# Kernel optimization log

Hardware: AMD Instinct MI355X
Metric: run time of the kernel (lower is better)

The kernel has to match this reference:

```python
"""Hybrid bidirectional encoder trunk (DEPTH layers) applied to two request groups with shared weights.

Per layer:
  mod = silu(c) @ w_ada + b_ada -> (shift1, scale1, gate1, shift2, scale2, gate2)      (adaLN)
  h   = rmsnorm(x) * (1 + scale1) + shift1
  z   = h @ w_in  -> [qA | kA | vA | qB | kB | vB | gateA | gateB]                    (one combined projection)
  A   = windowed GQA (+-128 tokens, QK-norm, ALiBi, per-head sink logit), banded 128-blocks
  B   = 2-D neighbourhood attention over the 64-wide token grid (QK-norm, per-head 2-D relative bias)
  m   = sigmoid(gateA) * (A @ w_br_a) + sigmoid(gateB) * (B @ w_br_b)
  x   = x + gate1 * (m @ w_out)
  h2  = rmsnorm(x) * (1 + scale2) + shift2
  x   = x + gate2 * (relu(h2 @ w_mlp1) ** 2 @ w_mlp2)
Inputs : x_prompt (BATCH, SEQ, D_MODEL), x_sample (DEC_BATCH, DEC_SEQ, D_MODEL),
         c_prompt (BATCH, D_MODEL), c_sample (DEC_BATCH, D_MODEL), weights stacked over DEPTH.
Outputs: (y_prompt (BATCH, SEQ, D_MODEL), y_sample (DEC_BATCH, DEC_SEQ, D_MODEL)).
"""
import jax, jax.numpy as jnp
from jax import lax

D_MODEL = 2048
BATCH = 16
SEQ = 2048
DEPTH = 2
DEC_BATCH = 4
DEC_SEQ = 4096

HEAD_DIM = 128
A_HEADS = D_MODEL // 256
A_KV_HEADS = A_HEADS // 4
A_WINDOW = 128
A_BLOCK = 128
B_HEADS = D_MODEL // 256
GRID_W = 64
NB_ROWS_MAX = 8
NB_COLS = 16
D_FF = 4 * D_MODEL
EPS = 1e-6
A_Q = A_HEADS * HEAD_DIM
A_KV = A_KV_HEADS * HEAD_DIM
B_W = B_HEADS * HEAD_DIM
IN_COLS = A_Q + 2 * A_KV + 3 * B_W + 2 * D_MODEL
NEG = -1e30


def _rms(x, g):
    xf = x.astype(jnp.float32)
    y = xf * lax.rsqrt(jnp.mean(xf * xf, axis=-1, keepdims=True) + EPS)
    return (y * g.astype(jnp.float32)).astype(x.dtype)


def _alibi_slopes(n_heads):
    return 2.0 ** (-8.0 * jnp.arange(1, n_heads + 1, dtype=jnp.float32) / n_heads)


def _window_gqa(q, k, v, sink):
    B, S, Hq, d = q.shape
    Hkv = k.shape[2]
    G = Hq // Hkv
    nb = S // A_BLOCK
    pad = ((0, 0), (A_BLOCK, A_BLOCK), (0, 0), (0, 0))
    kp = jnp.pad(k, pad).reshape(B, nb + 2, A_BLOCK, Hkv, d)
    vp = jnp.pad(v, pad).reshape(B, nb + 2, A_BLOCK, Hkv, d)
    kb = jnp.concatenate([kp[:, :-2], kp[:, 1:-1], kp[:, 2:]], axis=2)
    vb = jnp.concatenate([vp[:, :-2], vp[:, 1:-1], vp[:, 2:]], axis=2)
    qb = q.reshape(B, nb, A_BLOCK, Hkv, G, d)
    s = jnp.einsum('bnqhgd,bnshd->bnhgqs', qb, kb).astype(jnp.float32) * (d ** -0.5)
    i = jnp.arange(A_BLOCK)[:, None]
    j = jnp.arange(3 * A_BLOCK)[None, :]
    rel = A_BLOCK + i - j
    spos = jnp.arange(nb)[:, None] * A_BLOCK - A_BLOCK + jnp.arange(3 * A_BLOCK)[None, :]
    valid = (jnp.abs(rel) <= A_WINDOW)[None] & ((spos >= 0) & (spos < S))[:, None, :]
    slopes = _alibi_slopes(Hq).reshape(Hkv, G)
    alibi = -slopes[:, :, None, None] * jnp.abs(rel).astype(jnp.float32)[None, None]
    s = jnp.where(valid[None, :, None, None], s + alibi[None, None], NEG)
    sk = jnp.broadcast_to(sink.astype(jnp.float32).reshape(Hkv, G, 1, 1), s.shape[:-1] + (1,))
    p = jax.nn.softmax(jnp.concatenate([s, sk], axis=-1), axis=-1)[..., :-1]
    o = jnp.einsum('bnhgqs,bnshd->bnqhgd', p.astype(v.dtype), vb)
    return o.reshape(B, S, Hq * d)


def _neighbourhood_attn(q, k, v, rpb):
    B, S, H, d = q.shape
    rows = S // GRID_W
    kh = min(NB_ROWS_MAX, rows)
    r = jnp.arange(rows)
    r0 = jnp.clip(r - kh // 2, 0, rows - kh)
    row_idx = r0[:, None] + jnp.arange(kh)[None, :]
    c = jnp.arange(GRID_W)
    c0 = jnp.clip(c - NB_COLS // 2, 0, GRID_W - NB_COLS)
    col_ok = (c[None, :] >= c0[:, None]) & (c[None, :] < c0[:, None] + NB_COLS)
    qg = q.reshape(B, rows, GRID_W, H, d)
    kg = jnp.take(k.reshape(B, rows, GRID_W, H, d), row_idx, axis=1)
    vg = jnp.take(v.reshape(B, rows, GRID_W, H, d), row_idx, axis=1)
    s = jnp.einsum('brqhd,brjkhd->brhqjk', qg, kg).astype(jnp.float32) * (d ** -0.5)
    dr = row_idx - r[:, None] + (NB_ROWS_MAX - 1)
    dc = jnp.clip(c[None, :] - c[:, None], -(NB_COLS - 1), NB_COLS - 1) + (NB_COLS - 1)
    bias = rpb.astype(jnp.float32)[:, dr[:, None, :, None], dc[None, :, None, :]]
    s = s + jnp.transpose(bias, (1, 0, 2, 3, 4))[None]
    s = jnp.where(col_ok[None, None, None, :, None, :], s, NEG)
    p = jax.nn.softmax(s.reshape(B, rows, H, GRID_W, kh * GRID_W), axis=-1)
    p = p.reshape(B, rows, H, GRID_W, kh, GRID_W).astype(v.dtype)
    o = jnp.einsum('brhqjk,brjkhd->brqhd', p, vg)
    return o.reshape(B, S, H * d)


def _layer(x, c, w_ada, b_ada, ln1, ln2, w_in, qn_a, kn_a, qn_b, kn_b, sink_a, rpb_b,
           w_br_a, w_br_b, w_out, w_mlp1, w_mlp2):
    B, S, _ = x.shape
    mod = jax.nn.silu(c) @ w_ada + b_ada
    sh1, sc1, g1, sh2, sc2, g2 = jnp.split(mod[:, None, :], 6, axis=-1)
    h = _rms(x, ln1) * (1 + sc1) + sh1
    z = h @ w_in
    cuts = [A_Q, A_Q + A_KV, A_Q + 2 * A_KV, A_Q + 2 * A_KV + B_W,
            A_Q + 2 * A_KV + 2 * B_W, A_Q + 2 * A_KV + 3 * B_W,
            A_Q + 2 * A_KV + 3 * B_W + D_MODEL]
    qa, ka, va, qb, kb, vb, ga, gb = jnp.split(z, cuts, axis=-1)
    qa = _rms(qa.reshape(B, S, A_HEADS, HEAD_DIM), qn_a)
    ka = _rms(ka.reshape(B, S, A_KV_HEADS, HEAD_DIM), kn_a)
    va = va.reshape(B, S, A_KV_HEADS, HEAD_DIM)
    qb = _rms(qb.reshape(B, S, B_HEADS, HEAD_DIM), qn_b)
    kb = _rms(kb.reshape(B, S, B_HEADS, HEAD_DIM), kn_b)
    vb = vb.reshape(B, S, B_HEADS, HEAD_DIM)
    oa = _window_gqa(qa, ka, va, sink_a) @ w_br_a
    ob = _neighbourhood_attn(qb, kb, vb, rpb_b) @ w_br_b
    m = jax.nn.sigmoid(ga) * oa + jax.nn.sigmoid(gb) * ob
    x = x + g1 * (m @ w_out)
    h2 = _rms(x, ln2) * (1 + sc2) + sh2
    f = jnp.square(jax.nn.relu(h2 @ w_mlp1)) @ w_mlp2
    return x + g2 * f


def _trunk(x, c, w_ada, b_ada, ln1, ln2, w_in, qn_a, kn_a, qn_b, kn_b, sink_a, rpb_b,
           w_br_a, w_br_b, w_out, w_mlp1, w_mlp2):
    for l in range(DEPTH):
        x = _layer(x, c, w_ada[l], b_ada[l], ln1[l], ln2[l], w_in[l], qn_a[l], kn_a[l],
                   qn_b[l], kn_b[l], sink_a[l], rpb_b[l], w_br_a[l], w_br_b[l], w_out[l],
                   w_mlp1[l], w_mlp2[l])
    return x


def setup_inputs(seed: int = 0) -> dict:
    key = jax.random.key(seed)
    ks = jax.random.split(key, 24)
    f32 = jnp.float32

    def nrm(k, shape, scale):
        return jax.random.normal(k, shape, f32) * scale

    return {
        "x_prompt": nrm(ks[0], (BATCH, SEQ, D_MODEL), 1.0),
        "x_sample": nrm(ks[1], (DEC_BATCH, DEC_SEQ, D_MODEL), 1.0),
        "c_prompt": nrm(ks[2], (BATCH, D_MODEL), 1.0),
        "c_sample": nrm(ks[3], (DEC_BATCH, D_MODEL), 1.0),
        "w_ada": nrm(ks[4], (DEPTH, D_MODEL, 6 * D_MODEL), 0.5 * D_MODEL ** -0.5),
        "b_ada": nrm(ks[5], (DEPTH, 6 * D_MODEL), 0.02),
        "ln1": 1.0 + nrm(ks[6], (DEPTH, D_MODEL), 0.02),
        "ln2": 1.0 + nrm(ks[7], (DEPTH, D_MODEL), 0.02),
        "w_in": nrm(ks[8], (DEPTH, D_MODEL, IN_COLS), D_MODEL ** -0.5),
        "qn_a": 1.0 + nrm(ks[9], (DEPTH, HEAD_DIM), 0.02),
        "kn_a": 1.0 + nrm(ks[10], (DEPTH, HEAD_DIM), 0.02),
        "qn_b": 1.0 + nrm(ks[11], (DEPTH, HEAD_DIM), 0.02),
        "kn_b": 1.0 + nrm(ks[12], (DEPTH, HEAD_DIM), 0.02),
        "sink_a": nrm(ks[13], (DEPTH, A_HEADS), 0.5),
        "rpb_b": nrm(ks[14], (DEPTH, B_HEADS, 2 * NB_ROWS_MAX - 1, 2 * NB_COLS - 1), 0.1),
        "w_br_a": nrm(ks[15], (DEPTH, A_Q, D_MODEL), A_Q ** -0.5),
        "w_br_b": nrm(ks[16], (DEPTH, B_W, D_MODEL), B_W ** -0.5),
        "w_out": nrm(ks[17], (DEPTH, D_MODEL, D_MODEL), D_MODEL ** -0.5),
        "w_mlp1": nrm(ks[18], (DEPTH, D_MODEL, D_FF), D_MODEL ** -0.5),
        "w_mlp2": nrm(ks[19], (DEPTH, D_FF, D_MODEL), D_FF ** -0.5),
    }


def reference(x_prompt, x_sample, c_prompt, c_sample, w_ada, b_ada, ln1, ln2, w_in,
              qn_a, kn_a, qn_b, kn_b, sink_a, rpb_b, w_br_a, w_br_b, w_out, w_mlp1, w_mlp2):
    y_prompt = _trunk(x_prompt, c_prompt, w_ada, b_ada, ln1, ln2, w_in, qn_a, kn_a, qn_b, kn_b,
                      sink_a, rpb_b, w_br_a, w_br_b, w_out, w_mlp1, w_mlp2)
    y_sample = _trunk(x_sample, c_sample, w_ada, b_ada, ln1, ln2, w_in, qn_a, kn_a, qn_b, kn_b,
                      sink_a, rpb_b, w_br_a, w_br_b, w_out, w_mlp1, w_mlp2)
    return (y_prompt, y_sample)
```

## Files before the change

kernel.hip:

```cpp
#include <hip/hip_runtime.h>
#include <cstdio>
#include <cstdint>
namespace pg8 {
#define PG8_LAS __attribute__((address_space(3)))
typedef unsigned short bf16_t;
typedef short bf16x8 __attribute__((ext_vector_type(8)));
typedef float f32x4 __attribute__((ext_vector_type(4)));
typedef unsigned u32x4 __attribute__((ext_vector_type(4)));
constexpr int BM = 256, BK = 64, HALF = 128, HTB = HALF * BK * 2  , STAGE_BYTES = 8 * HTB, NXCD = 8, WGM = 8;

__host__ __device__ __forceinline__ int lds_byte(int r, int c) { const int st = (r >> 4) * 2 + (c >> 5), rr = r & 15, cc = c & 31, ob = rr * 64 + cc * 2; return st * 1024 + (ob ^ (((ob >> 9) & 1) << 5)); }
__host__ __device__ __forceinline__ void stage_rc(int b, int& R, int& C) { const int st = b / 1024, sb = b % 1024, swz = sb ^ (((sb >> 9) & 1) << 5); R = (st >> 1) * 16 + swz / 64; C = (st & 1) * 32 + (swz % 64) / 2; }
__host__ __device__ __forceinline__ int perm32(int rho) { const int n = rho >> 4, i = rho & 15; return 8 * (i >> 2) + 4 * n + (i & 3); }

struct Unit { int pm, pn; };
struct Gemm { const bf16_t* A; const bf16_t* Bt; int M, N, K, lda, ldb; };

struct StaticOrder {
    int nM, nN, nwg, G, c;
    __host__ __device__ void init(int M, int N, int G_, int c_) { nM = M / BM; nN = N / BM; nwg = nM * nN; G = G_; c = c_; }
    __host__ __device__ bool next(int i, Unit& u) const {
        const long L = (long)i * G + c; if (L >= nwg) return false;
        int wgid = (int)L; { const int q = nwg / NXCD, r = nwg % NXCD, xcd = wgid % NXCD, off = wgid / NXCD; wgid = (xcd < r ? xcd * (q + 1) : r * (q + 1) + (xcd - r) * q) + off; }
        const int nig = WGM * nN, gid = wgid / nig, fm = gid * WGM, gsz = (nM - fm) < WGM ? (nM - fm) : WGM;
// ... 95 lines not shown
        }
        if constexpr (ALIGN_EPI) { if (wr == 0) PG8_BAR; }
        if constexpr (!Epi::AFTER_DRAIN) { E(acc, cur, wr, wc, fr, fq); S.done(cur); }
        if (!has_next) break;
#pragma unroll
        for (int a = 0; a < 2; ++a)
#pragma unroll
            for (int b = 0; b < 2; ++b)
#pragma unroll
                for (int m = 0; m < 4; ++m)
#pragma unroll
                    for (int n = 0; n < 2; ++n) acc[a][b][m][n] = (f32x4){0.f, 0.f, 0.f, 0.f};
        cur = nxt; cA = nA; cB = nB; ++ui;
        if constexpr (ALIGN_EPI) { if (wr == 1) PG8_BAR; }
    }
    PG8_WAIT_V(0);
    if constexpr (!ALIGN_EPI) { if (wr == 0) PG8_BAR; }
    PG8_BAR;
    if constexpr (Epi::AFTER_DRAIN) { E.fused(acc, cur, wr, wc, fr, fq, lds, wid, lane); S.done(cur); }
#undef PG8_SA
#undef PG8_SB
#undef PG8_STAGE
#undef PG8_LDA
#undef PG8_LDB
#undef PG8_MMA
#undef PG8_WAIT_V
#undef PG8_WAIT_L
#undef PG8_BAR
#undef PG8_SCHED
}
}

namespace pg8 {
__device__ __forceinline__ float bf_lo(unsigned w) { return __uint_as_float(w << 16); }
__device__ __forceinline__ float bf_hi(unsigned w) { return __uint_as_float(w & 0xffff0000u); }
__device__ __forceinline__ float sigmoidf_fast(float g) { return __builtin_amdgcn_rcpf(1.0f + __builtin_amdgcn_exp2f(-1.4426950408889634f * g)); }

template <int ACT  > struct EpiStore {
    static constexpr bool PERM = true, AFTER_DRAIN = false;
    bf16_t* O; int ldc;
    __device__ __forceinline__ void operator()(const f32x4 (&acc)[2][2][4][2], const Unit& u, int wr, int wc, int fr, int fq) const {
        const int row0 = u.pm * BM + wr * 64 + fr, col0 = u.pn * BM + wc * 32 + 8 * fq;
#pragma unroll
        for (int ai = 0; ai < 2; ++ai)
#pragma unroll
            for (int m = 0; m < 4; ++m) { bf16_t* rowp = O + (size_t)(row0 + ai * HALF + m * 16) * ldc + col0;
#pragma unroll
                for (int bj = 0; bj < 2; ++bj) { f32x4 v0 = acc[ai][bj][m][0], v1 = acc[ai][bj][m][1];
                    if (ACT == 1) { const f32x4 z = (f32x4){0.f, 0.f, 0.f, 0.f}; v0 = __builtin_elementwise_max(v0, z); v1 = __builtin_elementwise_max(v1, z); v0 = v0 * v0; v1 = v1 * v1; }
                    u32x4 w; w.x = cvt_pk_bf16(v0[0], v0[1]); w.y = cvt_pk_bf16(v0[2], v0[3]); w.z = cvt_pk_bf16(v1[0], v1[1]); w.w = cvt_pk_bf16(v1[2], v1[3]);
                    *(u32x4*)(rowp + bj * HALF) = w; } }
    }
};
template <int MODE> struct EpiGate {
    static constexpr bool PERM = true, AFTER_DRAIN = false;
    const bf16_t* G; int ldg; const bf16_t* P; bf16_t* O; int ldo;
    __device__ __forceinline__ void operator()(const f32x4 (&acc)[2][2][4][2], const Unit& u, int wr, int wc, int fr, int fq) const {
        const int row0 = u.pm * BM + wr * 64 + fr, col0 = u.pn * BM + wc * 32 + 8 * fq;
#pragma unroll
        for (int ai = 0; ai < 2; ++ai)
#pragma unroll
            for (int m = 0; m < 4; ++m) { const size_t row = (size_t)(row0 + ai * HALF + m * 16);
#pragma unroll
                for (int bj = 0; bj < 2; ++bj) { const int col = col0 + bj * HALF;
                    const u32x4 gw = *(const u32x4*)(G + row * ldg + col);
                    f32x4 v0 = acc[ai][bj][m][0], v1 = acc[ai][bj][m][1];
                    v0[0] *= sigmoidf_fast(bf_lo(gw.x)); v0[1] *= sigmoidf_fast(bf_hi(gw.x)); v0[2] *= sigmoidf_fast(bf_lo(gw.y)); v0[3] *= sigmoidf_fast(bf_hi(gw.y));
                    v1[0] *= sigmoidf_fast(bf_lo(gw.z)); v1[1] *= sigmoidf_fast(bf_hi(gw.z)); v1[2] *= sigmoidf_fast(bf_lo(gw.w)); v1[3] *= sigmoidf_fast(bf_hi(gw.w));
                    if (MODE == 1) { const u32x4 pw = *(const u32x4*)(P + row * ldo + col);
                        v0[0] += bf_lo(pw.x); v0[1] += bf_hi(pw.x); v0[2] += bf_lo(pw.y); v0[3] += bf_hi(pw.y);
                        v1[0] += bf_lo(pw.z); v1[1] += bf_hi(pw.z); v1[2] += bf_lo(pw.w); v1[3] += bf_hi(pw.w); }
                    u32x4 w; w.x = cvt_pk_bf16(v0[0], v0[1]); w.y = cvt_pk_bf16(v0[2], v0[3]); w.z = cvt_pk_bf16(v1[0], v1[1]); w.w = cvt_pk_bf16(v1[2], v1[3]);
                    *(u32x4*)(O + row * ldo + col) = w; } }
    }
};
struct EpiRes {
    static constexpr bool PERM = false, AFTER_DRAIN = false;
    const float* xp; const float* xs; float* out; const float* modg; int row_off;
    __device__ __forceinline__ void operator()(const f32x4 (&acc)[2][2][4][2], const Unit& u, int wr, int wc, int fr, int fq) const {
        const int rowg = row_off + u.pm * BM;
        const int b = rowg < 32768 ? (rowg >> 11) : 16 + ((rowg - 32768) >> 12);
        const float* gvec = modg + (size_t)b * (6 * 2048);
        const float* base = xp ? (rowg < 32768 ? xp + (size_t)rowg * 2048 : xs + (size_t)(rowg - 32768) * 2048) : out + (size_t)rowg * 2048;
        float* op = out + (size_t)rowg * 2048;
        const int r0 = wr * 64 + fr, col0 = u.pn * BM + wc * 32 + 4 * fq;
        f32x4 gv[2][2];
#pragma unroll
        for (int bj = 0; bj < 2; ++bj)
#pragma unroll
            for (int n = 0; n < 2; ++n) gv[bj][n] = *(const f32x4*)(gvec + col0 + bj * HALF + n * 16);
#pragma unroll
        for (int ai = 0; ai < 2; ++ai)
#pragma unroll
            for (int m = 0; m < 4; ++m) { const size_t off = (size_t)(r0 + ai * HALF + m * 16) * 2048 + col0;
#pragma unroll
                for (int bj = 0; bj < 2; ++bj)
#pragma unroll
                    for (int n = 0; n < 2; ++n) { const f32x4 bs = *(const f32x4*)(base + off + bj * HALF + n * 16);
                        *(f32x4*)(op + off + bj * HALF + n * 16) = bs + gv[bj][n] * acc[ai][bj][m][n]; } }
    }
};
}

#ifndef MK_MULTI
#define MK_MULTI 0
#endif
#ifndef PG8_SP2
#define PG8_SP2 true
#endif
#ifndef PG8_ALIGN
#define PG8_ALIGN true
#endif

constexpr int NWAVES = 8;
constexpr int D = 2048, TTOK = 49152, TP = 32768, NSEQ = 20, INC = 8704, DFF = 8192, HD = 128;
constexpr int TC = 24576, NCH = 2, NLAYER = 2;
constexpr float RMS_EPS = 1e-6f, ATT_SCALE = 0.08838834764831845f, LOG2E = 1.4426950408889634f;
constexpr int ZC_QA = 0, ZC_KA = 1024, ZC_VA = 1280, ZC_QB = 1536, ZC_KB = 2560, ZC_VB = 3584, ZC_GA = 4608, ZC_GB = 6656;
static_assert(TTOK == NCH * TC && TC % 256 == 0 && TP % 256 == 0, "chunks");
enum { I_XP = 0, I_XS, I_CP, I_CS, I_WADA, I_BADA, I_LN1, I_LN2, I_WIN, I_QNA, I_KNA, I_QNB, I_KNB, I_SINK, I_RPB, I_WBRA, I_WBRB, I_WOUT, I_W1, I_W2, N_IN };

constexpr size_t MiB = 1u << 20;
constexpr size_t WS_CTL = 0, CTL_ZERO_BYTES = 1 * MiB;
constexpr size_t WS_MOD = 1 * MiB;
constexpr size_t WS_TBLA = 3 * MiB, WS_TBLB = 4 * MiB;
constexpr size_t WS_W = 8 * MiB, W_LAYER = 114 * MiB;
constexpr size_t WO_IN = 0, WO_BR = 34 * MiB, WO_OUT = 42 * MiB, WO_1 = 50 * MiB, WO_2 = 82 * MiB;
constexpr size_t WS_H = WS_W + 2 * W_LAYER;
constexpr size_t WS_Z = WS_H + 96 * MiB;
constexpr size_t WS_O = WS_Z + 408 * MiB;
constexpr size_t WS_MB = WS_O + 96 * MiB;
constexpr size_t WS_END = WS_MB + 96 * MiB;
static_assert((size_t)INC * 2048 * 2 == 34 * MiB && (size_t)TC * INC * 2 == 408 * MiB && (size_t)TC * D * 2 == 96 * MiB, "sizes");
constexpr int CW_TMO = 0, CW_BAR = 4096;

constexpr int RING_OFF = 0, RING_BYTES = 133120;
constexpr int LDSCTL_OFF = RING_BYTES, MISC_OFF = LDSCTL_OFF + 320;
constexpr int LDS_BYTES = 147456;
static_assert(MISC_OFF + 128 <= LDS_BYTES, "LDS map");

#define GAS __attribute__((address_space(1)))
#define LAS __attribute__((address_space(3)))
typedef unsigned short bf16;
typedef unsigned v4u __attribute__((ext_vector_type(4)));
typedef unsigned v2u __attribute__((ext_vector_type(2)));
typedef float f32x4 __attribute__((ext_vector_type(4)));
typedef GAS unsigned gu32;
#define RLX_AGENT __ATOMIC_RELAXED, __HIP_MEMORY_SCOPE_AGENT
#define LDS_WAIT() asm volatile("s_waitcnt lgkmcnt(0)" ::: "memory")
#define VM_WAIT() asm volatile("s_waitcnt vmcnt(0)" ::: "memory")
__device__ __forceinline__ unsigned f2bf(float f) { unsigned u = __builtin_bit_cast(unsigned, f); return (u + 0x7fffu + ((u >> 16) & 1u)) >> 16; }
__device__ __forceinline__ unsigned pk2(float lo, float hi) { return f2bf(lo) | (f2bf(hi) << 16); }
__device__ __forceinline__ float bflo(unsigned w) { return __uint_as_float(w << 16); }
__device__ __forceinline__ float bfhi(unsigned w) { return __uint_as_float(w & 0xffff0000u); }
__device__ __forceinline__ float wave_sum(float v) {
#pragma unroll
    for (int o = 1; o < 64; o <<= 1) v += __shfl_xor(v, o);
    return v;
}
__device__ __forceinline__ int seq_of(int row) { return row < TP ? (row >> 11) : 16 + ((row - TP) >> 12); }

#define XB_TMO      128
#define XB_XCNT(j)  (256  + 64 * (j))
#define XB_XSUB(j)  (1280 + 64 * (j))
#define XB_XGEN(j)  (2304 + 64 * (j))
#define XB_TOP      3328
#define XB_TOPGEN   3392
#define XCD_BAR_WORDS 3456
#define XB_SPIN_CAP (1u << 18)

__device__ __forceinline__ unsigned xb_ld(unsigned* p)              { return __hip_atomic_load(p, __ATOMIC_RELAXED, __HIP_MEMORY_SCOPE_AGENT); }
__device__ __forceinline__ unsigned xb_add(unsigned* p, unsigned v) { return __hip_atomic_fetch_add(p, v, __ATOMIC_RELAXED, __HIP_MEMORY_SCOPE_AGENT); }
__device__ __forceinline__ unsigned xb_xcc_id() { return (unsigned)__builtin_amdgcn_s_getreg((3 << 11) | 20) & 0xFu; }
#define XB_SPIN(cond, bar) do { unsigned _sp = 0; while (cond) { __builtin_amdgcn_s_sleep(1); \
    if ((++_sp & 255u) == 0u) { if (xb_ld(&(bar)[XB_TMO])) break; if (_sp > XB_SPIN_CAP) { atomicAdd(&(bar)[XB_TMO], 1u); break; } } } } while (0)

struct XcdBarrier {
    unsigned* bar; unsigned x;
    volatile LAS unsigned* st;
};

__device__ __forceinline__ XcdBarrier xcd_barrier_post(unsigned* bar, volatile LAS unsigned* st) {
    XcdBarrier b; b.bar = bar; b.x = xb_xcc_id(); b.st = st;
    if (threadIdx.x == 0) (void)xb_add(&bar[XB_XCNT(b.x)], 1u);
    return b;
}
__device__ __forceinline__ void xcd_barrier_complete(unsigned* bar, unsigned x, unsigned& nloc, unsigned& nx) {
    const unsigned G = gridDim.x * gridDim.y * gridDim.z;
    unsigned sum, cnt, mine, sp = 0u;
    for (;;) {
        sum = 0u; cnt = 0u; mine = 0u;
#pragma unroll
// ... 362 lines not shown
        for (int it = 0; it < 7; ++it) { const int hh = it * 4 + sub;
            if (hh < 26) {
                const int col = (hh < 10 ? hh * HD : 1536 + (hh - 10) * HD) + li * 8;
                const float* g = F.in[hh < 8 ? I_QNA : (hh < 10 ? I_KNA : (hh < 18 ? I_QNB : I_KNB))] + l * HD + li * 8;
                const v4u w = *(const v4u*)(zr + col);
                float f[8] = {bflo(w.x), bfhi(w.x), bflo(w.y), bfhi(w.y), bflo(w.z), bfhi(w.z), bflo(w.w), bfhi(w.w)};
                float ss = 0.f;
#pragma unroll
                for (int i = 0; i < 8; ++i) ss = fmaf(f[i], f[i], ss);
                ss += __shfl_xor(ss, 1); ss += __shfl_xor(ss, 2); ss += __shfl_xor(ss, 4); ss += __shfl_xor(ss, 8);
                const float rs = rsqrtf(ss * (1.f / HD) + RMS_EPS);
                const f32x4 g0 = *(const f32x4*)g, g1 = *(const f32x4*)(g + 4);
                v4u o; o.x = pk2(f[0] * rs * g0.x, f[1] * rs * g0.y); o.y = pk2(f[2] * rs * g0.z, f[3] * rs * g0.w); o.z = pk2(f[4] * rs * g1.x, f[5] * rs * g1.y); o.w = pk2(f[6] * rs * g1.z, f[7] * rs * g1.w);
                *(v4u*)(zr + col) = o;
            } }
    }
}

template <int MIXER> __device__ __forceinline__ void attn_fast(Frame& F, const int l, const int c0) {
    const bf16* Z = (const bf16*)(F.ws + WS_Z); bf16* O = (bf16*)(F.ws + WS_O);
    const float* tblA = (const float*)(F.ws + WS_TBLA); const float* tblB = (const float*)(F.ws + WS_TBLB) + (size_t)l * (8 * 15 * 2 * 2048);
    for (int ui = blockIdx.x; ui < (TC / 256) * 8; ui += F.G) {
        const int qb = ui >> 3, h = ui & 7, row0 = c0 + qb * 256;
        const int S = row0 < TP ? 2048 : 4096, pos0 = row0 < TP ? (row0 & 2047) : ((row0 - TP) & 4095);
        const int lq = qb * 256;
        if (MIXER == 0) {
            const int kvh = h >> 2, jlo = pos0 == 0 ? 2 : 0, jhi = (pos0 + 256 == S) ? 5 : 7, NT = jhi - jlo + 1;
            const int lk = lq - 128 + 64 * jlo;
            const float* tb = tblA + (size_t)h * (10 * 2048);
            const int wv = F.wave;
            auto tfn = [=](int j) -> const float* { const int idx = wv - 2 * (jlo + j) + 8; return ((unsigned)idx < 10u) ? tb + idx * 2048 : nullptr; };
            att::attn_unit<INC, D>(Z + (size_t)lq * INC + ZC_QA + h * HD, Z + (size_t)lk * INC + ZC_KA + kvh * HD, Z + (size_t)lk * INC + ZC_VA + kvh * HD,
                                   O + (size_t)lq * D + h * HD, NT, tfn, F.in[I_SINK][l * 8 + h] * LOG2E, F.lds + RING_OFF, F.tid);
        } else {
            const int rows = S >> 6, u4 = pos0 >> 6;
            const int lo_ = u4 - 4 < 0 ? 0 : (u4 - 4 > rows - 8 ? rows - 8 : u4 - 4), hiq = u4 + 3 - 4 < 0 ? 0 : (u4 - 1 > rows - 8 ? rows - 8 : u4 - 1);
            const int NT = hiq + 7 - lo_ + 1, lk = lq - pos0 + 64 * lo_;
            const int r = u4 + (F.wave >> 1), r0 = r - 4 < 0 ? 0 : (r - 4 > rows - 8 ? rows - 8 : r - 4);
            const float* tb = tblB + (size_t)(h * 15 * 2 + (F.wave & 1)) * 2048;
            auto tfn = [=](int j) -> const float* { const int kr = lo_ + j; return (kr >= r0 && kr <= r0 + 7) ? tb + (kr - r + 7) * (2 * 2048) : nullptr; };
            att::attn_unit<INC, D>(Z + (size_t)lq * INC + ZC_QB + h * HD, Z + (size_t)lk * INC + ZC_KB + h * HD, Z + (size_t)lk * INC + ZC_VB + h * HD,
                                   O + (size_t)lq * D + 1024 + h * HD, NT, tfn, -__builtin_inff(), F.lds + RING_OFF, F.tid);
        }
    }
}

#ifndef ATTN_FAST
#define ATTN_FAST 1
#endif
#ifndef SITE_MASK
#define SITE_MASK 0xffff
#endif
#define SITE(k) ((SITE_MASK >> (k)) & 1)
constexpr int PH_PER = 9, N_PHASES = 1 + 2 * 2 * PH_PER;
template <int l, int c> __device__ __forceinline__ void layer_chunk(Frame& F, const XcdBarrier& bar, const int lo, const int hi) {
#define RUN(ph) ((ph) >= lo && (ph) < hi)
#define SEAM(ph) do { if ((ph) + 1 < hi) xcd_barrier(bar); } while (0)
        unsigned char* wl = F.ws + WS_W + (size_t)l * W_LAYER;
        const pg8::bf16_t* WinT = (const pg8::bf16_t*)(wl + WO_IN); const pg8::bf16_t* WbrT = (const pg8::bf16_t*)(wl + WO_BR); const pg8::bf16_t* WoutT = (const pg8::bf16_t*)(wl + WO_OUT);
        const pg8::bf16_t* W1T = (const pg8::bf16_t*)(wl + WO_1); const pg8::bf16_t* W2T = (const pg8::bf16_t*)(wl + WO_2);
        pg8::bf16_t* Hb = (pg8::bf16_t*)(F.ws + WS_H); pg8::bf16_t* Zb = (pg8::bf16_t*)(F.ws + WS_Z); pg8::bf16_t* Ob = (pg8::bf16_t*)(F.ws + WS_O); pg8::bf16_t* Mb = (pg8::bf16_t*)(F.ws + WS_MB);
        {
            const int c0 = c * TC, pb = 1 + (l * NCH + c) * PH_PER;
            if (SITE(1) && RUN(pb + 0)) { norm_phase(F, l, 0, c0, l == 0); SEAM(pb + 0); }
            if (SITE(2) && RUN(pb + 1)) { pg8::Gemm g{Hb, WinT, TC, INC, D, D, D}; pg8::StaticOrder S; S.init(TC, INC, F.G, (int)blockIdx.x);
                pg8::EpiStore<0> E{Zb, INC};
                pg8::gemm_phase<pg8::EpiStore<0>, pg8::StaticOrder, PG8_ALIGN, PG8_SP2>(F.lds + RING_OFF, g, S, E); SEAM(pb + 1); }
            if (SITE(3) && RUN(pb + 2)) {
#if ATTN_FAST
                qk_norm_phase(F, l); xcd_barrier(bar); attn_fast<0>(F, l, c0); attn_fast<1>(F, l, c0);
#else
                attn_simple_A(F, l, c0); attn_simple_B(F, l, c0);
#endif
                SEAM(pb + 2); }
            if (SITE(4) && RUN(pb + 3)) { pg8::Gemm g{Ob, WbrT, TC, D, 1024, D, D}; pg8::StaticOrder S; S.init(TC, D, F.G, (int)blockIdx.x);
                pg8::EpiGate<0> E{Zb + ZC_GA, INC, nullptr, Hb, D};
                pg8::gemm_phase<pg8::EpiGate<0>, pg8::StaticOrder, PG8_ALIGN, PG8_SP2>(F.lds + RING_OFF, g, S, E); SEAM(pb + 3); }
            if (SITE(5) && RUN(pb + 4)) { pg8::Gemm g{Ob + 1024, WbrT + 1024, TC, D, 1024, D, D}; pg8::StaticOrder S; S.init(TC, D, F.G, (int)blockIdx.x);
                pg8::EpiGate<1> E{Zb + ZC_GB, INC, Hb, Mb, D};
                pg8::gemm_phase<pg8::EpiGate<1>, pg8::StaticOrder, PG8_ALIGN, PG8_SP2>(F.lds + RING_OFF, g, S, E); SEAM(pb + 4); }
            if (SITE(6) && RUN(pb + 5)) { pg8::Gemm g{Mb, WoutT, TC, D, D, D, D}; pg8::StaticOrder S; S.init(TC, D, F.G, (int)blockIdx.x);
                pg8::EpiRes E{l == 0 ? F.in[I_XP] : nullptr, F.in[I_XS], F.out, F.mod + ((size_t)l * NSEQ * 6 + 2) * D, c0};
                pg8::gemm_phase<pg8::EpiRes, pg8::StaticOrder, PG8_ALIGN, PG8_SP2>(F.lds + RING_OFF, g, S, E); SEAM(pb + 5); }
            if (SITE(7) && RUN(pb + 6)) { norm_phase(F, l, 1, c0, false); SEAM(pb + 6); }
            if (SITE(8) && RUN(pb + 7)) { pg8::Gemm g{Hb, W1T, TC, DFF, D, D, D}; pg8::StaticOrder S; S.init(TC, DFF, F.G, (int)blockIdx.x);
                pg8::EpiStore<1> E{Zb, DFF};
                pg8::gemm_phase<pg8::EpiStore<1>, pg8::StaticOrder, PG8_ALIGN, PG8_SP2>(F.lds + RING_OFF, g, S, E); SEAM(pb + 7); }
            if (SITE(9) && RUN(pb + 8)) { pg8::Gemm g{Zb, W2T, TC, D, DFF, DFF, DFF}; pg8::StaticOrder S; S.init(TC, D, F.G, (int)blockIdx.x);
                pg8::EpiRes E{nullptr, F.in[I_XS], F.out, F.mod + ((size_t)l * NSEQ * 6 + 5) * D, c0};
                pg8::gemm_phase<pg8::EpiRes, pg8::StaticOrder, PG8_ALIGN, PG8_SP2>(F.lds + RING_OFF, g, S, E); SEAM(pb + 8); }
        }
#undef RUN
#undef SEAM
}

struct Args { const float* in[N_IN]; float* out; unsigned char* ws; int ph_lo, ph_hi; };
__global__ void __launch_bounds__(NWAVES * 64, 2) enc_fwd(Args a) {
    extern __shared__ __attribute__((aligned(16))) unsigned char lds_raw[];
    Frame F;
    F.lds = (LAS unsigned char*)lds_raw;
    F.tid = threadIdx.x; F.lane = F.tid & 63; F.wave = __builtin_amdgcn_readfirstlane(F.tid >> 6);
    F.G = gridDim.x; F.gw = blockIdx.x * NWAVES + F.wave; F.ngw = F.G * NWAVES;
#pragma unroll
    for (int i = 0; i < N_IN; ++i) F.in[i] = a.in[i];
    F.out = a.out; F.ws = a.ws; F.mod = (float*)(a.ws + WS_MOD);
    gu32* ctl = (gu32*)(a.ws + WS_CTL);
    for (int u = F.tid; u < (LDS_BYTES - LDSCTL_OFF) / 4; u += NWAVES * 64) ((LAS unsigned*)(F.lds + LDSCTL_OFF))[u] = 0u;
    __syncthreads();
    volatile LAS unsigned* MISC = (volatile LAS unsigned*)(F.lds + MISC_OFF);
    XcdBarrier bar = xcd_barrier_post((unsigned*)(ctl + CW_BAR), MISC + 8);
    const int lo = a.ph_lo, hi = a.ph_hi;
#define RUN(ph) ((ph) >= lo && (ph) < hi)
#define SEAM(ph) do { if ((ph) + 1 < hi) xcd_barrier(bar); } while (0)

    if (SITE(0) && RUN(0)) { p0_mod(F); p0_tables(F); p0_weights(F); SEAM(0); }

    layer_chunk<0, 0>(F, bar, lo, hi); layer_chunk<0, 1>(F, bar, lo, hi); layer_chunk<1, 0>(F, bar, lo, hi); layer_chunk<1, 1>(F, bar, lo, hi);
    if (hi == N_PHASES && blockIdx.x == 0 && F.tid == 0) { if (__hip_atomic_load(ctl + CW_BAR + XB_TMO, RLX_AGENT) != 0u) F.out[0] = __builtin_nanf(""); }
#undef RUN
#undef SEAM
}

extern "C" void kernel_launch(void* const* d_in, const int* in_sizes, int n_in, void* d_out, int out_size, void* d_ws, size_t ws_size, hipStream_t stream) {
    static int grid = 0;
    if (grid == 0) {
        if (n_in != N_IN || out_size != TTOK * D || ws_size < WS_END) { fprintf(stderr, "kernel_launch: shape/workspace mismatch (n_in %d, out %d, ws %zu, need %zu); nothing launched\n", n_in, out_size, ws_size, (size_t)WS_END); grid = -1; return; }
        int dev = 0, cus = 0;
        if (hipGetDevice(&dev) != hipSuccess || hipDeviceGetAttribute(&cus, hipDeviceAttributeMultiprocessorCount, dev) != hipSuccess) { grid = -1; return; }
        if (hipFuncSetAttribute((const void*)enc_fwd, hipFuncAttributeMaxDynamicSharedMemorySize, LDS_BYTES) != hipSuccess) { fprintf(stderr, "kernel_launch: hipFuncSetAttribute failed\n"); grid = -1; return; }
        int per_cu = 0;
        if (hipOccupancyMaxActiveBlocksPerMultiprocessor(&per_cu, (const void*)enc_fwd, NWAVES * 64, LDS_BYTES) != hipSuccess || per_cu < 1) { fprintf(stderr, "kernel_launch: occupancy query says %d blocks per CU\n", per_cu); }
        (void)hipGetLastError();
        grid = cus;
    }
    if (grid < 0) return;
    if (hipMemsetAsync((char*)d_ws + WS_CTL, 0, CTL_ZERO_BYTES, stream) != hipSuccess) return;
    Args a{};
    for (int i = 0; i < N_IN; ++i) a.in[i] = (const float*)d_in[i];
    a.out = (float*)d_out; a.ws = (unsigned char*)d_ws;
#if MK_MULTI
    for (int ph = 0; ph < N_PHASES; ++ph) { a.ph_lo = ph; a.ph_hi = ph + 1; hipLaunchKernelGGL(enc_fwd, dim3(grid), dim3(NWAVES * 64), LDS_BYTES, stream, a); }
#else
    a.ph_lo = 0; a.ph_hi = N_PHASES;
    hipLaunchKernelGGL(enc_fwd, dim3(grid), dim3(NWAVES * 64), LDS_BYTES, stream, a);
#endif
    const hipError_t le = hipPeekAtLastError();
    if (le != hipSuccess) fprintf(stderr, "kernel_launch: launch failed: %s\n", hipGetErrorName(le));
}
```

Baseline: 12.19 ms.

## Fuse QK RMS-norm into input-projection GEMM epilogue; batch epilogue loads

Adds an EpiZ epilogue to the combined input projection GEMM. It computes per-row, per-head sums of squares through wave shuffles and an LDS partial buffer, then applies the rsqrt and the q/k gain before storing. This removes the separate qk_norm_phase and its grid-wide barrier ahead of attention. It also restructures the EpiGate and EpiRes epilogues to issue all global loads for a row group before doing the compute and stores, to expose memory-level parallelism. Separately, it adds REPEAT_MASK timing scaffolding that is off by default, plus an extra s_barrier inside the epilogue.

```diff
diff --git a/kernel.hip b/kernel.hip
--- a/kernel.hip
+++ b/kernel.hip
@@ -171,36 +171,87 @@
                     *(u32x4*)(rowp + bj * HALF) = w; } }
     }
 };
+struct EpiZ {
+    static constexpr bool PERM = true, AFTER_DRAIN = false;
+    bf16_t* O; int ldc; const float* qna; const float* kna; const float* qnb; const float* knb; PG8_LAS float* part;
+    __device__ __forceinline__ void operator()(const f32x4 (&acc)[2][2][4][2], const Unit& u, int wr, int wc, int fr, int fq) const {
+        const int row0 = u.pm * BM + wr * 64 + fr, col0 = u.pn * BM + wc * 32 + 8 * fq;
+        const float* gain = u.pn < 4 ? qna : (u.pn == 4 ? kna : (u.pn == 5 ? nullptr : (u.pn < 10 ? qnb : (u.pn < 14 ? knb : nullptr))));
+        float rs[2][4][2];
+        f32x4 g0 = (f32x4){1.f, 1.f, 1.f, 1.f}, g1 = g0;
+        if (gain != nullptr) {
+#pragma unroll
+            for (int ai = 0; ai < 2; ++ai)
+#pragma unroll
+                for (int m = 0; m < 4; ++m)
+#pragma unroll
+                    for (int bj = 0; bj < 2; ++bj) { const f32x4 a = acc[ai][bj][m][0], b = acc[ai][bj][m][1];
+                        float ss = (a[0] * a[0] + a[1] * a[1]) + (a[2] * a[2] + a[3] * a[3]) + (b[0] * b[0] + b[1] * b[1]) + (b[2] * b[2] + b[3] * b[3]);
+                        ss += __shfl_xor(ss, 16); ss += __shfl_xor(ss, 32);
+                        if (fq == 0) part[((ai * HALF + wr * 64 + m * 16 + fr) * 2 + bj) * 4 + wc] = ss; }
+            asm volatile("s_waitcnt lgkmcnt(0)" ::: "memory"); __builtin_amdgcn_s_barrier(); asm volatile("" ::: "memory");
+#pragma unroll
+            for (int ai = 0; ai < 2; ++ai)
+#pragma unroll
+                for (int m = 0; m < 4; ++m)
+#pragma unroll
+                    for (int bj = 0; bj < 2; ++bj) { const f32x4 p = *(const PG8_LAS f32x4*)(part + ((ai * HALF + wr * 64 + m * 16 + fr) * 2 + bj) * 4);
+                        rs[ai][m][bj] = rsqrtf(((p[0] + p[1]) + (p[2] + p[3])) * (1.f / 128.f) + 1e-6f); }
+            g0 = *(const f32x4*)(gain + wc * 32 + 8 * fq); g1 = *(const f32x4*)(gain + wc * 32 + 8 * fq + 4);
+        } else {
+#pragma unroll
+            for (int ai = 0; ai < 2; ++ai)
+#pragma unroll
+                for (int m = 0; m < 4; ++m) { rs[ai][m][0] = 1.f; rs[ai][m][1] = 1.f; }
+        }
+#pragma unroll
+        for (int ai = 0; ai < 2; ++ai)
+#pragma unroll
+            for (int m = 0; m < 4; ++m) { bf16_t* rowp = O + (size_t)(row0 + ai * HALF + m * 16) * ldc + col0;
+#pragma unroll
+                for (int bj = 0; bj < 2; ++bj) { const f32x4 v0 = acc[ai][bj][m][0] * g0 * rs[ai][m][bj], v1 = acc[ai][bj][m][1] * g1 * rs[ai][m][bj];
+                    u32x4 w; w.x = cvt_pk_bf16(v0[0], v0[1]); w.y = cvt_pk_bf16(v0[2], v0[3]); w.z = cvt_pk_bf16(v1[0], v1[1]); w.w = cvt_pk_bf16(v1[2], v1[3]);
+                    *(u32x4*)(rowp + bj * HALF) = w; } }
+    }
+};
 template <int MODE> struct EpiGate {
     static constexpr bool PERM = true, AFTER_DRAIN = false;
     const bf16_t* G; int ldg; const bf16_t* P; bf16_t* O; int ldo;
     __device__ __forceinline__ void operator()(const f32x4 (&acc)[2][2][4][2], const Unit& u, int wr, int wc, int fr, int fq) const {
         const int row0 = u.pm * BM + wr * 64 + fr, col0 = u.pn * BM + wc * 32 + 8 * fq;
 #pragma unroll
-        for (int ai = 0; ai < 2; ++ai)
-#pragma unroll
-            for (int m = 0; m < 4; ++m) { const size_t row = (size_t)(row0 + ai * HALF + m * 16);
-#pragma unroll
-                for (int bj = 0; bj < 2; ++bj) { const int col = col0 + bj * HALF;
-                    const u32x4 gw = *(const u32x4*)(G + row * ldg + col);
+        for (int ai = 0; ai < 2; ++ai) {
+            u32x4 gw[4][2], pw[4][2];
+#pragma unroll
+            for (int m = 0; m < 4; ++m)
+#pragma unroll
+                for (int bj = 0; bj < 2; ++bj) { const size_t row = (size_t)(row0 + ai * HALF + m * 16); const int col = col0 + bj * HALF;
+                    gw[m][bj] = *(const u32x4*)(G + row * ldg + col); if (MODE == 1) pw[m][bj] = *(const u32x4*)(P + row * ldo + col); }
+            asm volatile("" ::: "memory");
+#pragma unroll
+            for (int m = 0; m < 4; ++m)
+#pragma unroll
+                for (int bj = 0; bj < 2; ++bj) { const size_t row = (size_t)(row0 + ai * HALF + m * 16); const int col = col0 + bj * HALF; const u32x4 g4 = gw[m][bj];
                     f32x4 v0 = acc[ai][bj][m][0], v1 = acc[ai][bj][m][1];
-                    v0[0] *= sigmoidf_fast(bf_lo(gw.x)); v0[1] *= sigmoidf_fast(bf_hi(gw.x)); v0[2] *= sigmoidf_fast(bf_lo(gw.y)); v0[3] *= sigmoidf_fast(bf_hi(gw.y));
-                    v1[0] *= sigmoidf_fast(bf_lo(gw.z)); v1[1] *= sigmoidf_fast(bf_hi(gw.z)); v1[2] *= sigmoidf_fast(bf_lo(gw.w)); v1[3] *= sigmoidf_fast(bf_hi(gw.w));
-                    if (MODE == 1) { const u32x4 pw = *(const u32x4*)(P + row * ldo + col);
-                        v0[0] += bf_lo(pw.x); v0[1] += bf_hi(pw.x); v0[2] += bf_lo(pw.y); v0[3] += bf_hi(pw.y);
-                        v1[0] += bf_lo(pw.z); v1[1] += bf_hi(pw.z); v1[2] += bf_lo(pw.w); v1[3] += bf_hi(pw.w); }
+                    v0[0] *= sigmoidf_fast(bf_lo(g4.x)); v0[1] *= sigmoidf_fast(bf_hi(g4.x)); v0[2] *= sigmoidf_fast(bf_lo(g4.y)); v0[3] *= sigmoidf_fast(bf_hi(g4.y));
+                    v1[0] *= sigmoidf_fast(bf_lo(g4.z)); v1[1] *= sigmoidf_fast(bf_hi(g4.z)); v1[2] *= sigmoidf_fast(bf_lo(g4.w)); v1[3] *= sigmoidf_fast(bf_hi(g4.w));
+                    if (MODE == 1) { const u32x4 p4 = pw[m][bj];
+                        v0[0] += bf_lo(p4.x); v0[1] += bf_hi(p4.x); v0[2] += bf_lo(p4.y); v0[3] += bf_hi(p4.y);
+                        v1[0] += bf_lo(p4.z); v1[1] += bf_hi(p4.z); v1[2] += bf_lo(p4.w); v1[3] += bf_hi(p4.w); }
                     u32x4 w; w.x = cvt_pk_bf16(v0[0], v0[1]); w.y = cvt_pk_bf16(v0[2], v0[3]); w.z = cvt_pk_bf16(v1[0], v1[1]); w.w = cvt_pk_bf16(v1[2], v1[3]);
-                    *(u32x4*)(O + row * ldo + col) = w; } }
+                    *(u32x4*)(O + row * ldo + col) = w; }
+            asm volatile("" ::: "memory");
+        }
     }
 };
 struct EpiRes {
     static constexpr bool PERM = false, AFTER_DRAIN = false;
-    const float* xp; const float* xs; float* out; const float* modg; int row_off;
+    const float* xp; const float* xs; const float* xb; float* out; const float* modg; int row_off;
     __device__ __forceinline__ void operator()(const f32x4 (&acc)[2][2][4][2], const Unit& u, int wr, int wc, int fr, int fq) const {
         const int rowg = row_off + u.pm * BM;
         const int b = rowg < 32768 ? (rowg >> 11) : 16 + ((rowg - 32768) >> 12);
         const float* gvec = modg + (size_t)b * (6 * 2048);
-        const float* base = xp ? (rowg < 32768 ? xp + (size_t)rowg * 2048 : xs + (size_t)(rowg - 32768) * 2048) : out + (size_t)rowg * 2048;
+        const float* base = xp ? (rowg < 32768 ? xp + (size_t)rowg * 2048 : xs + (size_t)(rowg - 32768) * 2048) : xb + (size_t)rowg * 2048;
         float* op = out + (size_t)rowg * 2048;
         const int r0 = wr * 64 + fr, col0 = u.pn * BM + wc * 32 + 4 * fq;
         f32x4 gv[2][2];
@@ -209,14 +260,23 @@
 #pragma unroll
             for (int n = 0; n < 2; ++n) gv[bj][n] = *(const f32x4*)(gvec + col0 + bj * HALF + n * 16);
 #pragma unroll
-        for (int ai = 0; ai < 2; ++ai)
-#pragma unroll
-            for (int m = 0; m < 4; ++m) { const size_t off = (size_t)(r0 + ai * HALF + m * 16) * 2048 + col0;
+        for (int ai = 0; ai < 2; ++ai) {
+            f32x4 bs[4][2][2];
+#pragma unroll
+            for (int m = 0; m < 4; ++m)
 #pragma unroll
                 for (int bj = 0; bj < 2; ++bj)
 #pragma unroll
-                    for (int n = 0; n < 2; ++n) { const f32x4 bs = *(const f32x4*)(base + off + bj * HALF + n * 16);
-                        *(f32x4*)(op + off + bj * HALF + n * 16) = bs + gv[bj][n] * acc[ai][bj][m][n]; } }
+                    for (int n = 0; n < 2; ++n) bs[m][bj][n] = *(const f32x4*)(base + (size_t)(r0 + ai * HALF + m * 16) * 2048 + col0 + bj * HALF + n * 16);
+            asm volatile("" ::: "memory");
+#pragma unroll
+            for (int m = 0; m < 4; ++m)
+#pragma unroll
+                for (int bj = 0; bj < 2; ++bj)
+#pragma unroll
+                    for (int n = 0; n < 2; ++n) *(f32x4*)(op + (size_t)(r0 + ai * HALF + m * 16) * 2048 + col0 + bj * HALF + n * 16) = bs[m][bj][n] + gv[bj][n] * acc[ai][bj][m][n];
+            asm volatile("" ::: "memory");
+        }
     }
 };
 }
@@ -256,7 +316,8 @@
 constexpr int RING_OFF = 0, RING_BYTES = 133120;
 constexpr int LDSCTL_OFF = RING_BYTES, MISC_OFF = LDSCTL_OFF + 320;
 constexpr int LDS_BYTES = 147456;
-static_assert(MISC_OFF + 128 <= LDS_BYTES, "LDS map");
+constexpr int PART_OFF = 135168;
+static_assert(MISC_OFF + 128 <= PART_OFF && PART_OFF + 8192 <= LDS_BYTES, "LDS map");
 
 #define GAS __attribute__((address_space(1)))
 #define LAS __attribute__((address_space(3)))
@@ -725,6 +786,10 @@
 #define SITE_MASK 0xffff
 #endif
 #define SITE(k) ((SITE_MASK >> (k)) & 1)
+#ifndef REPEAT_MASK
+#define REPEAT_MASK 0
+#endif
+#define REP(k) ((REPEAT_MASK >> (k)) & 1)
 constexpr int PH_PER = 9, N_PHASES = 1 + 2 * 2 * PH_PER;
 template <int l, int c> __device__ __forceinline__ void layer_chunk(Frame& F, const XcdBarrier& bar, const int lo, const int hi) {
 #define RUN(ph) ((ph) >= lo && (ph) < hi)
@@ -735,33 +800,65 @@
         pg8::bf16_t* Hb = (pg8::bf16_t*)(F.ws + WS_H); pg8::bf16_t* Zb = (pg8::bf16_t*)(F.ws + WS_Z); pg8::bf16_t* Ob = (pg8::bf16_t*)(F.ws + WS_O); pg8::bf16_t* Mb = (pg8::bf16_t*)(F.ws + WS_MB);
         {
             const int c0 = c * TC, pb = 1 + (l * NCH + c) * PH_PER;
-            if (SITE(1) && RUN(pb + 0)) { norm_phase(F, l, 0, c0, l == 0); SEAM(pb + 0); }
-            if (SITE(2) && RUN(pb + 1)) { pg8::Gemm g{Hb, WinT, TC, INC, D, D, D}; pg8::StaticOrder S; S.init(TC, INC, F.G, (int)blockIdx.x);
-                pg8::EpiStore<0> E{Zb, INC};
-                pg8::gemm_phase<pg8::EpiStore<0>, pg8::StaticOrder, PG8_ALIGN, PG8_SP2>(F.lds + RING_OFF, g, S, E); SEAM(pb + 1); }
-            if (SITE(3) && RUN(pb + 2)) {
+            if (SITE(1) && RUN(pb + 0)) { { constexpr int rep = 0; (void)rep;  norm_phase(F, l, 0, c0, l == 0); SEAM(pb + 0);  }
+                if (REP(1)) { constexpr int rep = 1; (void)rep;  norm_phase(F, l, 0, c0, l == 0); SEAM(pb + 0);  } }
+            if (SITE(2) && RUN(pb + 1)) { { constexpr int rep = 0; (void)rep;  pg8::Gemm g{Hb, WinT, TC, INC, D, D, D}; pg8::StaticOrder S; S.init(TC, INC, F.G, (int)blockIdx.x);
+                pg8::EpiZ E{Zb, INC, F.in[I_QNA] + l * HD, F.in[I_KNA] + l * HD, F.in[I_QNB] + l * HD, F.in[I_KNB] + l * HD, (PG8_LAS float*)(F.lds + PART_OFF)};
+                pg8::gemm_phase<pg8::EpiZ, pg8::StaticOrder, true, PG8_SP2>(F.lds + RING_OFF, g, S, E); SEAM(pb + 1);  }
+                if (REP(2)) { constexpr int rep = 1; (void)rep;  pg8::Gemm g{Hb, WinT, TC, INC, D, D, D}; pg8::StaticOrder S; S.init(TC, INC, F.G, (int)blockIdx.x);
+                pg8::EpiZ E{Zb, INC, F.in[I_QNA] + l * HD, F.in[I_KNA] + l * HD, F.in[I_QNB] + l * HD, F.in[I_KNB] + l * HD, (PG8_LAS float*)(F.lds + PART_OFF)};
+                pg8::gemm_phase<pg8::EpiZ, pg8::StaticOrder, true, PG8_SP2>(F.lds + RING_OFF, g, S, E); SEAM(pb + 1);  } }
+            if (SITE(3) && RUN(pb + 2)) { { constexpr int rep = 0; (void)rep;
 #if ATTN_FAST
-                qk_norm_phase(F, l); xcd_barrier(bar); attn_fast<0>(F, l, c0); attn_fast<1>(F, l, c0);
+                attn_fast<0>(F, l, c0); attn_fast<1>(F, l, c0);
 #else
                 attn_simple_A(F, l, c0); attn_simple_B(F, l, c0);
 #endif
-                SEAM(pb + 2); }
-            if (SITE(4) && RUN(pb + 3)) { pg8::Gemm g{Ob, WbrT, TC, D, 1024, D, D}; pg8::StaticOrder S; S.init(TC, D, F.G, (int)blockIdx.x);
+                SEAM(pb + 2);  }
+                if (REP(3)) { constexpr int rep = 1; (void)rep;
+#if ATTN_FAST
+                attn_fast<0>(F, l, c0); attn_fast<1>(F, l, c0);
+#else
+                attn_simple_A(F, l, c0); attn_simple_B(F, l, c0);
+#endif
+                SEAM(pb + 2);  } }
+            if (SITE(4) && RUN(pb + 3)) { { constexpr int rep = 0; (void)rep;  pg8::Gemm g{Ob, WbrT, TC, D, 1024, D, D}; pg8::StaticOrder S; S.init(TC, D, F.G, (int)blockIdx.x);
                 pg8::EpiGate<0> E{Zb + ZC_GA, INC, nullptr, Hb, D};
-                pg8::gemm_phase<pg8::EpiGate<0>, pg8::StaticOrder, PG8_ALIGN, PG8_SP2>(F.lds + RING_OFF, g, S, E); SEAM(pb + 3); }
-            if (SITE(5) && RUN(pb + 4)) { pg8::Gemm g{Ob + 1024, WbrT + 1024, TC, D, 1024, D, D}; pg8::StaticOrder S; S.init(TC, D, F.G, (int)blockIdx.x);
+                pg8::gemm_phase<pg8::EpiGate<0>, pg8::StaticOrder, PG8_ALIGN, PG8_SP2>(F.lds + RING_OFF, g, S, E); SEAM(pb + 3);  }
+                if (REP(4)) { constexpr int rep = 1; (void)rep;  pg8::Gemm g{Ob, WbrT, TC, D, 1024, D, D}; pg8::StaticOrder S; S.init(TC, D, F.G, (int)blockIdx.x);
+                pg8::EpiGate<0> E{Zb + ZC_GA, INC, nullptr, Hb, D};
+                pg8::gemm_phase<pg8::EpiGate<0>, pg8::StaticOrder, PG8_ALIGN, PG8_SP2>(F.lds + RING_OFF, g, S, E); SEAM(pb + 3);  } }
+            if (SITE(5) && RUN(pb + 4)) { { constexpr int rep = 0; (void)rep;  pg8::Gemm g{Ob + 1024, WbrT + 1024, TC, D, 1024, D, D}; pg8::StaticOrder S; S.init(TC, D, F.G, (int)blockIdx.x);
                 pg8::EpiGate<1> E{Zb + ZC_GB, INC, Hb, Mb, D};
-                pg8::gemm_phase<pg8::EpiGate<1>, pg8::StaticOrder, PG8_ALIGN, PG8_SP2>(F.lds + RING_OFF, g, S, E); SEAM(pb + 4); }
-            if (SITE(6) && RUN(pb + 5)) { pg8::Gemm g{Mb, WoutT, TC, D, D, D, D}; pg8::StaticOrder S; S.init(TC, D, F.G, (int)blockIdx.x);
-                pg8::EpiRes E{l == 0 ? F.in[I_XP] : nullptr, F.in[I_XS], F.out, F.mod + ((size_t)l * NSEQ * 6 + 2) * D, c0};
-                pg8::gemm_phase<pg8::EpiRes, pg8::StaticOrder, PG8_ALIGN, PG8_SP2>(F.lds + RING_OFF, g, S, E); SEAM(pb + 5); }
-            if (SITE(7) && RUN(pb + 6)) { norm_phase(F, l, 1, c0, false); SEAM(pb + 6); }
-            if (SITE(8) && RUN(pb + 7)) { pg8::Gemm g{Hb, W1T, TC, DFF, D, D, D}; pg8::StaticOrder S; S.init(TC, DFF, F.G, (int)blockIdx.x);
+                pg8::gemm_phase<pg8::EpiGate<1>, pg8::StaticOrder, PG8_ALIGN, PG8_SP2>(F.lds + RING_OFF, g, S, E); SEAM(pb + 4);  }
+                if (REP(5)) { constexpr int rep = 1; (void)rep;  pg8::Gemm g{Ob + 1024, WbrT + 1024, TC, D, 1024, D, D}; pg8::StaticOrder S; S.init(TC, D, F.G, (int)blockIdx.x);
+                pg8::EpiGate<1> E{Zb + ZC_GB, INC, Hb, Mb, D};
+                pg8::gemm_phase<pg8::EpiGate<1>, pg8::StaticOrder, PG8_ALIGN, PG8_SP2>(F.lds + RING_OFF, g, S, E); SEAM(pb + 4);  } }
+            if (SITE(6) && RUN(pb + 5)) { { constexpr int rep = 0; (void)rep;  pg8::Gemm g{Mb, WoutT, TC, D, D, D, D}; pg8::StaticOrder S; S.init(TC, D, F.G, (int)blockIdx.x);
+                pg8::EpiRes E{l == 0 ? F.in[I_XP] : nullptr, F.in[I_XS], F.out, (REP(6) && rep) ? (float*)(F.ws + WS_Z) - (size_t)c0 * D : F.out, F.mod + ((size_t)l * NSEQ * 6 + 2) * D, c0};
+                pg8::gemm_phase<pg8::EpiRes, pg8::StaticOrder, PG8_ALIGN, PG8_SP2>(F.lds + RING_OFF, g, S, E); SEAM(pb + 5);  }
+                if (REP(6)) { constexpr int rep = 1; (void)rep;  pg8::Gemm g{Mb, WoutT, TC, D, D, D, D}; pg8::StaticOrder S; S.init(TC, D, F.G, (int)blockIdx.x);
+                pg8::EpiRes E{l == 0 ? F.in[I_XP] : nullptr, F.in[I_XS], F.out, (REP(6) && rep) ? (float*)(F.ws + WS_Z) - (size_t)c0 * D : F.out, F.mod + ((size_t)l * NSEQ * 6 + 2) * D, c0};
+                pg8::gemm_phase<pg8::EpiRes, pg8::StaticOrder, PG8_ALIGN, PG8_SP2>(F.lds + RING_OFF, g, S, E); SEAM(pb + 5);  } }
+            if (SITE(7) && RUN(pb + 6)) { { constexpr int rep = 0; (void)rep;  norm_phase(F, l, 1, c0, false); SEAM(pb + 6);  }
+                if (REP(7)) { constexpr int rep = 1; (void)rep;  norm_phase(F, l, 1, c0, false); SEAM(pb + 6);  } }
+#ifdef PROBE_G5_HALFK
+            if (SITE(8) && RUN(pb + 7)) { pg8::Gemm g{Hb, W1T, TC, DFF, 1024, D, D}; pg8::StaticOrder S; S.init(TC, DFF, F.G, (int)blockIdx.x);
                 pg8::EpiStore<1> E{Zb, DFF};
-                pg8::gemm_phase<pg8::EpiStore<1>, pg8::StaticOrder, PG8_ALIGN, PG8_SP2>(F.lds + RING_OFF, g, S, E); SEAM(pb + 7); }
-            if (SITE(9) && RUN(pb + 8)) { pg8::Gemm g{Zb, W2T, TC, D, DFF, DFF, DFF}; pg8::StaticOrder S; S.init(TC, D, F.G, (int)blockIdx.x);
-                pg8::EpiRes E{nullptr, F.in[I_XS], F.out, F.mod + ((size_t)l * NSEQ * 6 + 5) * D, c0};
-                pg8::gemm_phase<pg8::EpiRes, pg8::StaticOrder, PG8_ALIGN, PG8_SP2>(F.lds + RING_OFF, g, S, E); SEAM(pb + 8); }
+                pg8::gemm_phase<pg8::EpiStore<1>, pg8::StaticOrder, PG8_ALIGN, PG8_SP2>(F.lds + RING_OFF, g, S, E); xcd_barrier(bar); }
+#endif
+            if (SITE(8) && RUN(pb + 7)) { { constexpr int rep = 0; (void)rep;  pg8::Gemm g{Hb, W1T, TC, DFF, D, D, D}; pg8::StaticOrder S; S.init(TC, DFF, F.G, (int)blockIdx.x);
+                pg8::EpiStore<1> E{Zb, DFF};
+                pg8::gemm_phase<pg8::EpiStore<1>, pg8::StaticOrder, PG8_ALIGN, PG8_SP2>(F.lds + RING_OFF, g, S, E); SEAM(pb + 7);  }
+                if (REP(8)) { constexpr int rep = 1; (void)rep;  pg8::Gemm g{Hb, W1T, TC, DFF, D, D, D}; pg8::StaticOrder S; S.init(TC, DFF, F.G, (int)blockIdx.x);
+                pg8::EpiStore<1> E{Zb, DFF};
+                pg8::gemm_phase<pg8::EpiStore<1>, pg8::StaticOrder, PG8_ALIGN, PG8_SP2>(F.lds + RING_OFF, g, S, E); SEAM(pb + 7);  } }
+            if (SITE(9) && RUN(pb + 8)) { { constexpr int rep = 0; (void)rep;  pg8::Gemm g{Zb, W2T, TC, D, DFF, DFF, DFF}; pg8::StaticOrder S; S.init(TC, D, F.G, (int)blockIdx.x);
+                pg8::EpiRes E{nullptr, F.in[I_XS], F.out, (REP(9) && rep) ? (float*)(F.ws + WS_O) - (size_t)c0 * D : F.out, F.mod + ((size_t)l * NSEQ * 6 + 5) * D, c0};
+                pg8::gemm_phase<pg8::EpiRes, pg8::StaticOrder, PG8_ALIGN, PG8_SP2>(F.lds + RING_OFF, g, S, E); SEAM(pb + 8);  }
+                if (REP(9)) { constexpr int rep = 1; (void)rep;  pg8::Gemm g{Zb, W2T, TC, D, DFF, DFF, DFF}; pg8::StaticOrder S; S.init(TC, D, F.G, (int)blockIdx.x);
+                pg8::EpiRes E{nullptr, F.in[I_XS], F.out, (REP(9) && rep) ? (float*)(F.ws + WS_O) - (size_t)c0 * D : F.out, F.mod + ((size_t)l * NSEQ * 6 + 5) * D, c0};
+                pg8::gemm_phase<pg8::EpiRes, pg8::StaticOrder, PG8_ALIGN, PG8_SP2>(F.lds + RING_OFF, g, S, E); SEAM(pb + 8);  } }
         }
 #undef RUN
 #undef SEAM
@@ -786,7 +883,8 @@
 #define RUN(ph) ((ph) >= lo && (ph) < hi)
 #define SEAM(ph) do { if ((ph) + 1 < hi) xcd_barrier(bar); } while (0)
 
-    if (SITE(0) && RUN(0)) { p0_mod(F); p0_tables(F); p0_weights(F); SEAM(0); }
+    if (SITE(0) && RUN(0)) { { constexpr int rep = 0; (void)rep;  p0_mod(F); p0_tables(F); p0_weights(F); SEAM(0);  }
+        if (REP(0)) { constexpr int rep = 1; (void)rep;  p0_mod(F); p0_tables(F); p0_weights(F); SEAM(0);  } }
 
     layer_chunk<0, 0>(F, bar, lo, hi); layer_chunk<0, 1>(F, bar, lo, hi); layer_chunk<1, 0>(F, bar, lo, hi); layer_chunk<1, 1>(F, bar, lo, hi);
     if (hi == N_PHASES && blockIdx.x == 0 && F.tid == 0) { if (__hip_atomic_load(ctl + CW_BAR + XB_TMO, RLX_AGENT) != 0u) F.out[0] = __builtin_nanf(""); }
```

Result: faster. 11.87 ms (-2.7%).
